# Kernel tuning notes

Hardware: AMD Instinct MI355X
Metric: run time of the kernel (lower is better)

The kernel has to match this reference:

```python
import jax, jax.numpy as jnp
from jax import lax
import numpy as np

D_MODEL = 1024
BATCH = 4
SEQ = 4096
DEPTH = 4

D_MIX = D_MODEL
MIX_CHUNK = 128
SPATIAL_CHUNK = 128
M_WIDTH = 3 * D_MODEL // 8
M_HEADS = 4
M_HEAD_DIM = M_WIDTH // M_HEADS
M_CONV = 4
M_BLOCK = 4
M_NBLOCKS = M_WIDTH // M_BLOCK
R_WIDTH = 3 * D_MODEL // 8
R_HEADS = 6
R_HEAD_DIM = R_WIDTH // R_HEADS
ROPE_THETA = 10000.0
G_WIDTH = D_MIX - M_WIDTH - R_WIDTH
G_GROUPS = 4
G_GROUP_DIM = G_WIDTH // G_GROUPS
D_FF = 4 * D_MODEL
EPS = 1e-6
IN_SIZES = (M_WIDTH, M_WIDTH, M_HEADS, M_HEADS, R_WIDTH, R_WIDTH, R_WIDTH, R_WIDTH, G_WIDTH, G_WIDTH)
N_IN = 2 * M_WIDTH + 2 * M_HEADS + 4 * R_WIDTH + 2 * G_WIDTH


def rmsnorm(x, g):
    xf = x.astype(jnp.float32)
    y = xf * lax.rsqrt(jnp.mean(jnp.square(xf), axis=-1, keepdims=True) + EPS)
    return (y * g.astype(jnp.float32)).astype(x.dtype)


def causal_depthwise_conv(x, w, b):
    k_w = w.shape[0]
    s = x.shape[1]
    xp = jnp.pad(x, ((0, 0), (k_w - 1, 0), (0, 0)))
    return sum(xp[:, j:j + s] * w[j] for j in range(k_w)) + b


def rotary(x):
    s, d = x.shape[1], x.shape[3]
    half = d // 2
    pos = jnp.arange(s, dtype=jnp.float32)
    freqs = ROPE_THETA ** (-jnp.arange(half, dtype=jnp.float32) / half)
    ang = pos[:, None] * freqs[None, :]
    cos = jnp.cos(ang)[None, :, None, :]
    sin = jnp.sin(ang)[None, :, None, :]
    xf = x.astype(jnp.float32)
    x1, x2 = xf[..., :half], xf[..., half:]
    return jnp.concatenate([x1 * cos - x2 * sin, x2 * cos + x1 * sin], axis=-1)


def to_chunks(x, chunk):
    b, s = x.shape[0], x.shape[1]
    xc = x.astype(jnp.float32).reshape((b, s // chunk, chunk) + x.shape[2:])
    perm = (0, 3, 1, 2) + tuple(range(4, xc.ndim))
    return xc.transpose(perm)


def from_chunks(x):
    b, h, nc, l, d = x.shape
    return x.transpose(0, 2, 3, 1, 4).reshape(b, nc * l, h, d)


def mlstm_chunkwise(q, k, v, i_pre, f_pre):
    d = q.shape[-1]
    l = MIX_CHUNK
    qc = to_chunks(q, l)
    kc = to_chunks(k, l) * (d ** -0.5)
    vc = to_chunks(v, l)
    ig = to_chunks(i_pre, l)
    logf = jax.nn.log_sigmoid(to_chunks(f_pre, l))
    bcum = jnp.cumsum(logf, axis=-1)
    b_end = bcum[..., -1]
    causal = jnp.tril(jnp.ones((l, l), dtype=bool))
    dmat = jnp.where(causal, bcum[..., :, None] - bcum[..., None, :] + ig[..., None, :], -jnp.inf)
    w_end = b_end[..., None] - bcum + ig
    a_c = jnp.max(w_end, axis=-1)
    e_end = jnp.exp(w_end - a_c[..., None])
    c_chunk = jnp.einsum('bhcl,bhcld,bhcle->bhcde', e_end, kc, vc)
    n_chunk = jnp.einsum('bhcl,bhcld->bhcd', e_end, kc)

    def step(carry, inp):
        c_st, n_st, m_st = carry
        be, ac, cc, nc = inp
        m_new = jnp.maximum(be + m_st, ac)
        s_old = jnp.exp(be + m_st - m_new)
        s_new = jnp.exp(ac - m_new)
        c_new = s_old[..., None, None] * c_st + s_new[..., None, None] * cc
        n_new = s_old[..., None] * n_st + s_new[..., None] * nc
        return (c_new, n_new, m_new), (c_st, n_st, m_st)

    bsz, h = qc.shape[0], qc.shape[1]
    init = (jnp.zeros((bsz, h, d, d), jnp.float32), jnp.zeros((bsz, h, d), jnp.float32),
            jnp.zeros((bsz, h), jnp.float32))
    xs = (jnp.moveaxis(b_end, 2, 0), jnp.moveaxis(a_c, 2, 0),
          jnp.moveaxis(c_chunk, 2, 0), jnp.moveaxis(n_chunk, 2, 0))
    _, (c_prev, n_prev, m_prev) = lax.scan(step, init, xs)
    c_prev = jnp.moveaxis(c_prev, 0, 2)
    n_prev = jnp.moveaxis(n_prev, 0, 2)
    m_prev = jnp.moveaxis(m_prev, 0, 2)

    inter_log = bcum + m_prev[..., None]
    m_t = jnp.maximum(inter_log, jnp.max(dmat, axis=-1))
    s_inter = jnp.exp(inter_log - m_t)
    wts = jnp.exp(dmat - m_t[..., None])
    scores = jnp.einsum('bhcld,bhcsd->bhcls', qc, kc) * wts
    num = (jnp.einsum('bhcls,bhcse->bhcle', scores, vc)
           + s_inter[..., None] * jnp.einsum('bhcld,bhcde->bhcle', qc, c_prev))
    den = jnp.sum(scores, axis=-1) + s_inter * jnp.einsum('bhcld,bhcd->bhcl', qc, n_prev)
    hout = num / jnp.maximum(jnp.abs(den), jnp.exp(-m_t))[..., None]
    return from_chunks(hout)


def retention_chunkwise(q, k, v):
    h, d = q.shape[2], q.shape[3]
    l = MIX_CHUNK
    qc = to_chunks(q, l)
    kc = to_chunks(k, l) * (d ** -0.5)
    vc = to_chunks(v, l)
    log_gamma = jnp.log(1.0 - 2.0 ** (-5.0 - jnp.arange(h, dtype=jnp.float32)))
    pos = jnp.arange(l, dtype=jnp.float32)
    causal = jnp.tril(jnp.ones((l, l), dtype=bool))
    rel = jnp.where(causal, pos[:, None] - pos[None, :], 0.0)
    decay = jnp.where(causal, jnp.exp(rel[None] * log_gamma[:, None, None]), 0.0)
    scores = jnp.einsum('bhcld,bhcsd->bhcls', qc, kc) * decay[None, :, None]
    intra = jnp.einsum('bhcls,bhcse->bhcle', scores, vc)
    zeta = jnp.exp((l - 1.0 - pos)[None, :] * log_gamma[:, None])
    kv_chunk = jnp.einsum('bhcld,bhcle,hl->bhcde', kc, vc, zeta)
    chunk_decay = jnp.exp(l * log_gamma)[None, :, None, None]

    def step(r_st, kv):
        return chunk_decay * r_st + kv, r_st

    bsz = qc.shape[0]
    _, r_prev = lax.scan(step, jnp.zeros((bsz, h, d, d), jnp.float32), jnp.moveaxis(kv_chunk, 2, 0))
    r_prev = jnp.moveaxis(r_prev, 0, 2)
    xi = jnp.exp((pos + 1.0)[None, :] * log_gamma[:, None])
    cross = jnp.einsum('bhcld,bhcde->bhcle', qc, r_prev) * xi[None, :, None, :, None]
    return from_chunks(intra + cross)


def chunked_spatial_gating(u, v, w_s, b_s):
    bsz, s, g, e = v.shape
    l = SPATIAL_CHUNK
    causal = jnp.tril(jnp.ones((l, l), dtype=bool))
    w = jnp.where(causal[None], w_s, 0.0).astype(v.dtype)
    vc = v.reshape(bsz, s // l, l, g, e)
    mixed = jnp.einsum('gts,bcsge->bctge', w, vc) + b_s.T.astype(v.dtype)[None, None, :, :, None]
    return u * mixed.reshape(bsz, s, g, e)


def hybrid_mixer(h, w_in, m_conv_w, m_conv_b, m_wq, m_wk, m_wv, m_i_bias, m_f_bias, m_norm_g,
                 m_skip, r_norm_g, g_norm_g, g_ws, g_bs, w_out):
    bsz, s, _ = h.shape
    dt = h.dtype
    proj = h @ w_in
    split_at = list(np.cumsum(IN_SIZES)[:-1])
    m_x, m_z, m_i, m_f, r_q, r_k, r_v, r_g, g_u, g_v = jnp.split(proj, split_at, axis=-1)

    x_c = jax.nn.silu(causal_depthwise_conv(m_x, m_conv_w, m_conv_b))
    xc_b = x_c.reshape(bsz, s, M_NBLOCKS, M_BLOCK)
    xm_b = m_x.reshape(bsz, s, M_NBLOCKS, M_BLOCK)
    q = jnp.einsum('bsni,nij->bsnj', xc_b, m_wq).reshape(bsz, s, M_HEADS, M_HEAD_DIM)
    k = jnp.einsum('bsni,nij->bsnj', xc_b, m_wk).reshape(bsz, s, M_HEADS, M_HEAD_DIM)
    v = jnp.einsum('bsni,nij->bsnj', xm_b, m_wv).reshape(bsz, s, M_HEADS, M_HEAD_DIM)
    hm = mlstm_chunkwise(q, k, v, m_i + m_i_bias, m_f + m_f_bias)
    hm = rmsnorm(hm, m_norm_g.reshape(M_HEADS, M_HEAD_DIM)).reshape(bsz, s, M_WIDTH).astype(dt)
    out_m = (hm + m_skip * x_c) * jax.nn.silu(m_z)

    rq = rotary(r_q.reshape(bsz, s, R_HEADS, R_HEAD_DIM))
    rk = rotary(r_k.reshape(bsz, s, R_HEADS, R_HEAD_DIM))
    hr = retention_chunkwise(rq, rk, r_v.reshape(bsz, s, R_HEADS, R_HEAD_DIM))
    hr = rmsnorm(hr, r_norm_g.reshape(R_HEADS, R_HEAD_DIM)).reshape(bsz, s, R_WIDTH).astype(dt)
    out_r = hr * jax.nn.silu(r_g)

    gu = jax.nn.gelu(g_u)
    gv = rmsnorm(jax.nn.gelu(g_v), g_norm_g)
    out_g = chunked_spatial_gating(gu.reshape(bsz, s, G_GROUPS, G_GROUP_DIM),
                                   gv.reshape(bsz, s, G_GROUPS, G_GROUP_DIM),
                                   g_ws, g_bs).reshape(bsz, s, G_WIDTH)

    return jnp.concatenate([out_m, out_r, out_g], axis=-1) @ w_out


def setup_inputs(seed: int = 0) -> dict:
    key = jax.random.key(seed)
    ks = jax.random.split(key, 24)
    f32 = jnp.float32

    def nrm(k, shape, scale):
        return jax.random.normal(k, shape, f32) * scale

    def gain(k, shape):
        return 1.0 + 0.05 * jax.random.normal(k, shape, f32)

    x = jax.random.normal(ks[0], (BATCH, SEQ, D_MODEL), f32)
    norm_mix_g = gain(ks[1], (DEPTH, D_MODEL))
    w_in = nrm(ks[2], (DEPTH, D_MODEL, N_IN), D_MODEL ** -0.5)
    m_conv_w = nrm(ks[3], (DEPTH, M_CONV, M_WIDTH), M_CONV ** -0.5)
    m_conv_b = nrm(ks[4], (DEPTH, M_WIDTH), 0.02)
    m_wq = nrm(ks[5], (DEPTH, M_NBLOCKS, M_BLOCK, M_BLOCK), M_BLOCK ** -0.5)
    m_wk = nrm(ks[6], (DEPTH, M_NBLOCKS, M_BLOCK, M_BLOCK), M_BLOCK ** -0.5)
    m_wv = nrm(ks[7], (DEPTH, M_NBLOCKS, M_BLOCK, M_BLOCK), M_BLOCK ** -0.5)
    m_i_bias = nrm(ks[8], (DEPTH, M_HEADS), 0.1)
    m_f_bias = (jnp.linspace(3.0, 6.0, M_HEADS, dtype=f32)[None, :]
                + nrm(ks[9], (DEPTH, M_HEADS), 0.1))
    m_norm_g = gain(ks[10], (DEPTH, M_WIDTH))
    m_skip = gain(ks[11], (DEPTH, M_WIDTH))
    r_norm_g = gain(ks[12], (DEPTH, R_WIDTH))
    g_norm_g = gain(ks[13], (DEPTH, G_WIDTH))
    g_ws = nrm(ks[14], (DEPTH, G_GROUPS, SPATIAL_CHUNK, SPATIAL_CHUNK), SPATIAL_CHUNK ** -0.5)
    g_bs = gain(ks[15], (DEPTH, G_GROUPS, SPATIAL_CHUNK))
    w_out = nrm(ks[16], (DEPTH, D_MIX, D_MODEL), D_MIX ** -0.5)
    norm_ff_g = gain(ks[17], (DEPTH, D_MODEL))
    w_ff1 = nrm(ks[18], (DEPTH, D_MODEL, D_FF), D_MODEL ** -0.5)
    w_ff2 = nrm(ks[19], (DEPTH, D_FF, D_MODEL), D_FF ** -0.5)
    final_norm_g = gain(ks[20], (D_MODEL,))
    return {"x": x, "norm_mix_g": norm_mix_g, "w_in": w_in, "m_conv_w": m_conv_w,
            "m_conv_b": m_conv_b, "m_wq": m_wq, "m_wk": m_wk, "m_wv": m_wv,
            "m_i_bias": m_i_bias, "m_f_bias": m_f_bias, "m_norm_g": m_norm_g,
            "m_skip": m_skip, "r_norm_g": r_norm_g, "g_norm_g": g_norm_g,
            "g_ws": g_ws, "g_bs": g_bs, "w_out": w_out, "norm_ff_g": norm_ff_g,
            "w_ff1": w_ff1, "w_ff2": w_ff2, "final_norm_g": final_norm_g}


def reference(x, norm_mix_g, w_in, m_conv_w, m_conv_b, m_wq, m_wk, m_wv, m_i_bias, m_f_bias,
              m_norm_g, m_skip, r_norm_g, g_norm_g, g_ws, g_bs, w_out, norm_ff_g, w_ff1, w_ff2,
              final_norm_g):
    for layer in range(DEPTH):
        h = rmsnorm(x, norm_mix_g[layer])
        x = x + hybrid_mixer(h, w_in[layer], m_conv_w[layer], m_conv_b[layer], m_wq[layer],
                             m_wk[layer], m_wv[layer], m_i_bias[layer], m_f_bias[layer],
                             m_norm_g[layer], m_skip[layer], r_norm_g[layer], g_norm_g[layer],
                             g_ws[layer], g_bs[layer], w_out[layer])
        h2 = rmsnorm(x, norm_ff_g[layer])
        x = x + jnp.square(jax.nn.relu(h2 @ w_ff1[layer])) @ w_ff2[layer]
    return rmsnorm(x, final_norm_g)
```

## Files before the change

### kernel.hip

```cpp
#define EPI_BATCH 1
#include <hip/hip_runtime.h>
#include <hip/hip_cooperative_groups.h>
#include <cstdio>
#include <cstdint>
namespace cg = cooperative_groups;
namespace pg8 {
#define PG8_LAS __attribute__((address_space(3)))
typedef unsigned short bf16_t;
typedef short bf16x8 __attribute__((ext_vector_type(8)));
typedef float f32x4 __attribute__((ext_vector_type(4)));
typedef unsigned u32x4 __attribute__((ext_vector_type(4)));
constexpr int BM = 256, BK = 64, HALF = 128, HTB = HALF * BK * 2  , STAGE_BYTES = 8 * HTB, NXCD = 8, WGM = 8;

__host__ __device__ __forceinline__ int lds_byte(int r, int c) { const int st = (r >> 4) * 2 + (c >> 5), rr = r & 15, cc = c & 31, ob = rr * 64 + cc * 2; return st * 1024 + (ob ^ (((ob >> 9) & 1) << 5)); }
__host__ __device__ __forceinline__ void stage_rc(int b, int& R, int& C) { const int st = b / 1024, sb = b % 1024, swz = sb ^ (((sb >> 9) & 1) << 5); R = (st >> 1) * 16 + swz / 64; C = (st & 1) * 32 + (swz % 64) / 2; }
__host__ __device__ __forceinline__ int perm32(int rho) { const int n = rho >> 4, i = rho & 15; return 8 * (i >> 2) + 4 * n + (i & 3); }

struct Unit { int pm, pn; };
struct Gemm { const bf16_t* A; const bf16_t* Bt; int M, N, K; };

struct StaticOrder {
    int nM, nN, nwg, G, c;
    __host__ __device__ void init(int M, int N, int G_, int c_) { nM = M / BM; nN = N / BM; nwg = nM * nN; G = G_; c = c_; }
    __host__ __device__ bool next(int i, Unit& u) const {
        const long L = (long)i * G + c; if (L >= nwg) return false;
        int wgid = (int)L; { const int q = nwg / NXCD, r = nwg % NXCD, xcd = wgid % NXCD, off = wgid / NXCD; wgid = (xcd < r ? xcd * (q + 1) : r * (q + 1) + (xcd - r) * q) + off; }
        const int nig = WGM * nN, gid = wgid / nig, fm = gid * WGM, gsz = (nM - fm) < WGM ? (nM - fm) : WGM;
        u.pm = fm + ((wgid % nig) % gsz); u.pn = (wgid % nig) / gsz; return true;
    }
    __device__ __forceinline__ void a_ready(const Unit&) const {}
    __device__ __forceinline__ void done(const Unit&) const {}
};

__device__ __forceinline__ unsigned cvt_pk_bf16(float lo, float hi) { unsigned r; asm volatile("v_cvt_pk_bf16_f32 %0, %1, %2" : "=v"(r) : "v"(lo), "v"(hi)); return r; }
typedef float f32x2 __attribute__((ext_vector_type(2)));
template <int ACT> struct EpiBf16 {
    static constexpr bool PERM = true, AFTER_DRAIN = false;
    bf16_t* O; int ldc;
    __device__ __forceinline__ void operator()(const f32x4 (&acc)[2][2][4][2], const Unit& u, int wr, int wc, int fr, int fq) const {
        const int row0 = u.pm * BM + wr * 64 + fr; const int col0 = u.pn * BM + wc * 32 + 8 * fq;
#pragma unroll
        for (int ai = 0; ai < 2; ++ai)
#pragma unroll
            for (int m = 0; m < 4; ++m) { bf16_t* rowp = O + (size_t)(row0 + ai * HALF + m * 16) * ldc + col0;
#pragma unroll
                for (int bj = 0; bj < 2; ++bj) { f32x4 v0 = acc[ai][bj][m][0], v1 = acc[ai][bj][m][1];
                    if (ACT == 2) {
#pragma unroll
                        for (int e = 0; e < 4; ++e) { float a = fmaxf(v0[e], 0.f), b = fmaxf(v1[e], 0.f); v0[e] = a * a; v1[e] = b * b; } }
                    u32x4 w; w.x = cvt_pk_bf16(v0[0], v0[1]); w.y = cvt_pk_bf16(v0[2], v0[3]); w.z = cvt_pk_bf16(v1[0], v1[1]); w.w = cvt_pk_bf16(v1[2], v1[3]);
                    *(u32x4*)(rowp + bj * HALF) = w; } }
    }
};
// ... 507 lines not shown
        }
    }
}
template <bool FULL>
__device__ __forceinline__ void mlstm_stage_compute(const MStage& R, ldsp XC, ldsp Q, ldsp K, ldsp VT, const LAS float* eend, int tid) {
    if (tid < 384) {
        const int blk = tid % 24, rg = tid / 24, l0 = rg * 8;
        f32x4 xm[11];
#pragma unroll
        for (int r = 0; r < 11; ++r) xm[r] = (f32x4){bflo(R.xr[r].x), bfhi(R.xr[r].x), bflo(R.xr[r].y), bfhi(R.xr[r].y)};
        const float kscale = 0.10206207261596575f;
        unsigned vpk[4][4], kpk[4][4];
        float vprev[4], kprev[4];
#pragma unroll
        for (int li = 0; li < 8; ++li) {
            f32x4 xc = R.cb;
#pragma unroll
            for (int j = 0; j < 4; ++j) xc = xc + R.cw[j] * xm[li + j];
            { const f32x2 s01 = silu2((f32x2){xc.x, xc.y}), s23 = silu2((f32x2){xc.z, xc.w}); xc = (f32x4){s01.x, s01.y, s23.x, s23.y}; }
            const f32x4 xr = xm[li + 3];
            f32x4 kk = (xc.x * R.wk[0] + xc.y * R.wk[1]) + (xc.z * R.wk[2] + xc.w * R.wk[3]);
            const f32x4 vv = (xr.x * R.wv[0] + xr.y * R.wv[1]) + (xr.z * R.wv[2] + xr.w * R.wv[3]);
            const int l = l0 + li;
            if (FULL) {
                const f32x4 qq = (xc.x * R.wq[0] + xc.y * R.wq[1]) + (xc.z * R.wq[2] + xc.w * R.wq[3]);
                kk = kk * kscale;
                *(LAS v2u*)(XC + l * 192 + blk * 8) = (v2u){pk2(xc.x, xc.y), pk2(xc.z, xc.w)};
                *(LAS v2u*)(Q + l * 208 + blk * 8) = (v2u){pk2(qq.x, qq.y), pk2(qq.z, qq.w)};
                *(LAS v2u*)(K + l * 208 + blk * 8) = (v2u){pk2(kk.x, kk.y), pk2(kk.z, kk.w)};
            } else {
                kk = kk * (kscale * eend[l]);
            }
            if (li & 1) {
#pragma unroll
                for (int jj = 0; jj < 4; ++jj) { vpk[jj][li >> 1] = pk2(vprev[jj], vv[jj]); if (!FULL) kpk[jj][li >> 1] = pk2(kprev[jj], kk[jj]); }
            } else {
#pragma unroll
                for (int jj = 0; jj < 4; ++jj) { vprev[jj] = vv[jj]; kprev[jj] = kk[jj]; }
            }
        }
#pragma unroll
        for (int jj = 0; jj < 4; ++jj) {
            *(LAS v4u*)(VT + (blk * 4 + jj) * 272 + l0 * 2) = (v4u){vpk[jj][0], vpk[jj][1], vpk[jj][2], vpk[jj][3]};
            if (!FULL) *(LAS v4u*)(K + (blk * 4 + jj) * 272 + l0 * 2) = (v4u){kpk[jj][0], kpk[jj][1], kpk[jj][2], kpk[jj][3]};
        }
    }
}

__device__ __forceinline__ void fill_vt_tail(ldsp VT, int tid) {
    if (tid < 384) return;
    const int i = tid - 384;
#pragma unroll
    for (int r = 0; r < 2; ++r) { const int idx = i + 128 * r;
        const int row = idx >> 4, c16 = idx & 15; const unsigned w = row == 0 ? 0x3f803f80u : 0u;
        *(LAS v4u*)(VT + (96 + row) * 272 + c16 * 16) = (v4u){w, w, w, w}; }
}

__device__ __forceinline__ void phaseC_mlstm(ArgsP a, int L, int item, ldsp lds, int tid, int lane, int wave) {
    const int bh = item >> 5, c = item & 31, b = bh >> 2, h = bh & 3;
    const int t0 = b * SEQ + c * 128, s0 = c * 128;
    ldsp EKT = lds, VT = lds + 26112;
    LAS float* eend = (LAS float*)(lds + 56576);
    const float* gates = (const float*)(a->ws + WS_GATES);
    float* scal = (float*)(a->ws + WS_SCAL);
    float i0 = 0.f, i1 = 0.f, f0 = 0.f, f1 = 0.f;
    if (wave == 7) { const float* gp = gates + (size_t)(t0 + 2 * lane) * 8; i0 = gp[h]; f0 = gp[4 + h]; i1 = gp[8 + h]; f1 = gp[12 + h]; }
    MStage R; mlstm_stage_load<false>(a, L, h, t0, s0, tid, R);
    if (wave == 7) {
        float b0, b1; gates_cumsum(f0, f1, b0, b1, lane);
        const float b_end = __shfl(b1, 63);
        const float w0 = b_end - b0 + i0, w1 = b_end - b1 + i1;
        float mx = fmaxf(w0, w1);
#pragma unroll
        for (int o = 1; o < 64; o <<= 1) mx = fmaxf(mx, __shfl_xor(mx, o));
        eend[2 * lane] = __expf(w0 - mx); eend[2 * lane + 1] = __expf(w1 - mx);
        if (lane == 0) { scal[item] = b_end; scal[512 + item] = mx; }
    }
    fill_vt_tail(VT, tid);
    __syncthreads();
    mlstm_stage_compute<false>(R, lds, lds, EKT, VT, eend, tid);
    __syncthreads();
    float* st = (float*)(a->ws + WS_MST) + (size_t)item * NE_M;
    const int fr = lane & 15, fq = lane >> 4;
    for (int tile = wave; tile < 42; tile += 8) {
        const int et = tile / 6, dt = tile % 6;
        f32x4 acc = {0.f, 0.f, 0.f, 0.f};
#pragma unroll
        for (int ks = 0; ks < 4; ++ks) {
            const bf16x8 av = *(const LAS bf16x8*)(VT + (et * 16 + fr) * 272 + ks * 64 + fq * 16);
            const bf16x8 bv = *(const LAS bf16x8*)(EKT + (dt * 16 + fr) * 272 + ks * 64 + fq * 16);
            acc = MFMA16(av, bv, acc);
        }
#pragma unroll
        for (int j = 0; j < 4; ++j) { const int e = et * 16 + fq * 4 + j; if (e < 97) st[e * 96 + dt * 16 + fr] = acc[j]; }
    }
    __syncthreads();
}

__device__ __forceinline__ float ret_log_gamma(int h) { return __logf(1.f - exp2f(-5.f - (float)h)); }

__device__ __forceinline__ void rotary16(const bf16* rowp, const float* cs, const float* sn, int j0, float scale, v4u& o1, v4u& o2) {
    const v4u u1 = *(const v4u*)(rowp + j0), u2 = *(const v4u*)(rowp + 32 + j0);
    const f32x4 c0 = *(const f32x4*)(cs + j0), c1 = *(const f32x4*)(cs + j0 + 4), s0 = *(const f32x4*)(sn + j0), s1 = *(const f32x4*)(sn + j0 + 4);
    float x1[8] = {bflo(u1.x), bfhi(u1.x), bflo(u1.y), bfhi(u1.y), bflo(u1.z), bfhi(u1.z), bflo(u1.w), bfhi(u1.w)};
    float x2[8] = {bflo(u2.x), bfhi(u2.x), bflo(u2.y), bfhi(u2.y), bflo(u2.z), bfhi(u2.z), bflo(u2.w), bfhi(u2.w)};
    float cc[8] = {c0.x, c0.y, c0.z, c0.w, c1.x, c1.y, c1.z, c1.w}, ss[8] = {s0.x, s0.y, s0.z, s0.w, s1.x, s1.y, s1.z, s1.w};
    float y1[8], y2[8];
// ... 61 lines not shown
#pragma unroll
        for (int i = 0; i < 8; ++i) { const v4u u = *(const v4u*)(vp + part * 64 + i * 8); const unsigned w[4] = {u.x, u.y, u.z, u.w};
#pragma unroll
            for (int q = 0; q < 4; ++q) { const f32x2 g = gelu2((f32x2){bflo(w[q]), bfhi(w[q])}); ss += g.x * g.x + g.y * g.y; } }
        ss += __shfl_xor(ss, 1); ss += __shfl_xor(ss, 2);
        const float rstd = rsqrtf(ss * (1.f / 256.f) + EPS);
        const float* gn = a->in[I_GNG] + (size_t)L * 256 + g * 64 + part * 16;
#pragma unroll
        for (int i = 0; i < 2; ++i) { const v4u u = *(const v4u*)(vp + g * 64 + part * 16 + i * 8); const unsigned w[4] = {u.x, u.y, u.z, u.w}; unsigned o[4];
#pragma unroll
            for (int q = 0; q < 4; ++q) { const f32x2 g = gelu2((f32x2){bflo(w[q]), bfhi(w[q])}) * rstd; o[q] = pk2(g.x * gn[i * 8 + 2 * q], g.y * gn[i * 8 + 2 * q + 1]); }
            store_T8(GVT, part * 16 + i * 8, 272, l, (v4u){o[0], o[1], o[2], o[3]}); }
    }
    {
        const float* wsrc = a->in[I_GWS] + ((size_t)L * 4 + g) * 128 * 128;
#pragma unroll
        for (int i = 0; i < 8; ++i) { const int idx4 = tid + 512 * i, t = idx4 >> 5, s4 = (idx4 & 31) * 4;
            f32x4 w = *(const f32x4*)(wsrc + (size_t)t * 128 + s4);
            if (s4 + 0 > t) w.x = 0.f; if (s4 + 1 > t) w.y = 0.f; if (s4 + 2 > t) w.z = 0.f; if (s4 + 3 > t) w.w = 0.f;
            *(LAS v2u*)(W + t * 272 + s4 * 2) = (v2u){pk2(w.x, w.y), pk2(w.z, w.w)}; }
    }
    __syncthreads();
    const int fr = lane & 15, fq = lane >> 4;
    const float* bs = a->in[I_GBS] + ((size_t)L * 4 + g) * 128;
    float bbv[4]; unsigned short uv[4][4];
#pragma unroll
    for (int j = 0; j < 4; ++j) { bbv[j] = bs[wave * 16 + fq * 4 + j];
#pragma unroll
        for (int n = 0; n < 4; ++n) uv[j][n] = proj[(size_t)(t0 + wave * 16 + fq * 4 + j) * NP + PC_GU + g * 64 + n * 16 + fr]; }
    f32x4 acc[4];
#pragma unroll
    for (int n = 0; n < 4; ++n) acc[n] = (f32x4){0.f, 0.f, 0.f, 0.f};
#pragma unroll
    for (int ks = 0; ks < 4; ++ks) {
        if (ks * 32 <= wave * 16 + 15) {
            const bf16x8 av = *(const LAS bf16x8*)(W + (wave * 16 + fr) * 272 + ks * 64 + fq * 16);
#pragma unroll
            for (int n = 0; n < 4; ++n) { const bf16x8 bv = *(const LAS bf16x8*)(GVT + (n * 16 + fr) * 272 + ks * 64 + fq * 16); acc[n] = MFMA16(av, bv, acc[n]); }
        }
    }
#pragma unroll
    for (int j = 0; j < 4; ++j) { const int t = wave * 16 + fq * 4 + j; const float bb = bbv[j];
#pragma unroll
        for (int n = 0; n < 4; n += 2) { const int e = n * 16 + fr;
            const f32x2 gu = gelu2((f32x2){bf2f(uv[j][n]), bf2f(uv[j][n + 1])});
            cat[(size_t)(t0 + t) * DM + CAT_G + g * 64 + e] = f2bf(gu.x * (acc[n][j] + bb));
            cat[(size_t)(t0 + t) * DM + CAT_G + g * 64 + e + 16] = f2bf(gu.y * (acc[n + 1][j] + bb)); } }
    __syncthreads();
}

__device__ __forceinline__ void phaseD(ArgsP a, ldsp lds, int tid) {
    LAS float* so = (LAS float*)lds; LAS float* sn = so + 512;
    float* scal = (float*)(a->ws + WS_SCAL);
    const int gt = blockIdx.x * NTHR + tid, NT = gridDim.x * NTHR;
    constexpr int TOT_M = 16 * NE_M, TOT_R = 24 * NE_R;
    float v0[32]; float* p0 = nullptr; int bh0 = 0; float dec0 = 0.f; const bool m0 = gt < TOT_M;
    if (m0) { bh0 = gt / NE_M; p0 = (float*)(a->ws + WS_MST) + (size_t)bh0 * NCH * NE_M + (gt - bh0 * NE_M);
#pragma unroll
        for (int c = 0; c < 32; ++c) v0[c] = p0[(size_t)c * NE_M];
    } else if (gt < TOT_M + TOT_R) { const int j = gt - TOT_M; bh0 = j >> 12; dec0 = __expf(128.f * ret_log_gamma(bh0 % 6)); p0 = (float*)(a->ws + WS_RST) + (size_t)bh0 * NCH * NE_R + (j & 4095);
#pragma unroll
        for (int c = 0; c < 32; ++c) v0[c] = p0[(size_t)c * NE_R];
    }
    if (tid < 16) {
        float be[32], ac[32];
#pragma unroll
        for (int c = 0; c < 32; ++c) { be[c] = scal[tid * 32 + c]; ac[c] = scal[512 + tid * 32 + c]; }
        float m = 0.f;
#pragma unroll
        for (int c = 0; c < 32; ++c) { const float mn = fmaxf(be[c] + m, ac[c]); so[tid * 32 + c] = __expf(be[c] + m - mn); sn[tid * 32 + c] = __expf(ac[c] - mn);
            if (blockIdx.x == 0) scal[1024 + tid * 32 + c] = m; m = mn; }
    }
    __syncthreads();
    if (p0 != nullptr) {
        float st = 0.f;
        if (m0) {
#pragma unroll
            for (int c = 0; c < 32; ++c) { p0[(size_t)c * NE_M] = st; st = so[bh0 * 32 + c] * st + sn[bh0 * 32 + c] * v0[c]; }
        } else {
#pragma unroll
            for (int c = 0; c < 32; ++c) { p0[(size_t)c * NE_R] = st; st = dec0 * st + v0[c]; }
        }
    }
    for (int idx = gt + NT; idx < TOT_M + TOT_R; idx += NT) {
        float v[32];
        if (idx < TOT_M) {
            const int bh = idx / NE_M, e = idx - bh * NE_M;
            float* p = (float*)(a->ws + WS_MST) + (size_t)bh * NCH * NE_M + e;
#pragma unroll
            for (int c = 0; c < 32; ++c) v[c] = p[(size_t)c * NE_M];
            float st = 0.f;
#pragma unroll
            for (int c = 0; c < 32; ++c) { p[(size_t)c * NE_M] = st; st = so[bh * 32 + c] * st + sn[bh * 32 + c] * v[c]; }
        } else {
            const int j = idx - TOT_M, bh = j >> 12, e = j & 4095, h = bh % 6;
            const float dec = __expf(128.f * ret_log_gamma(h));
            float* p = (float*)(a->ws + WS_RST) + (size_t)bh * NCH * NE_R + e;
#pragma unroll
            for (int c = 0; c < 32; ++c) v[c] = p[(size_t)c * NE_R];
            float st = 0.f;
#pragma unroll
            for (int c = 0; c < 32; ++c) { p[(size_t)c * NE_R] = st; st = dec * st + v[c]; }
        }
    }
    __syncthreads();
}

__device__ __forceinline__ void phaseE_mlstm(ArgsP a, int L, int item, ldsp lds, int tid, int lane, int wave) {
    const int bh = item >> 5, c = item & 31, b = bh >> 2, h = bh & 3;
    const int t0 = b * SEQ + c * 128, s0 = c * 128;
    ldsp XC = lds, Q = lds + 24576, K = lds + 51200, VT = lds + 77824, SC = lds + 108288, CT = SC;
    LAS float* fl = (LAS float*)(lds + 143104);
    LAS float* bcum = fl, *gsv = fl + 256, *mmv = fl + 384;
    const float* gates = (const float*)(a->ws + WS_GATES);
    const float* scal = (const float*)(a->ws + WS_SCAL);
    const bf16* proj = (const bf16*)(a->ws + WS_PROJ);
    bf16* cat = (bf16*)(a->ws + WS_CAT);
    const float m_prev = scal[1024 + item];
    float i0 = 0.f, i1 = 0.f, f0 = 0.f, f1 = 0.f;
    if (wave == 7) { const float* gp = gates + (size_t)(t0 + 2 * lane) * 8; i0 = gp[h]; f0 = gp[4 + h]; i1 = gp[8 + h]; f1 = gp[12 + h]; }
    MStage R; mlstm_stage_load<true>(a, L, h, t0, s0, tid, R);
    f32x4 ctv[6];
    {   const float* st = (const float*)(a->ws + WS_MST) + (size_t)item * NE_M;
#pragma unroll
        for (int i = 0; i < 6; ++i) { const int idx4 = tid + 512 * i, e = idx4 / 24, d4 = (idx4 % 24) * 4;
            ctv[i] = (f32x4){0.f, 0.f, 0.f, 0.f}; if (e < 97) ctv[i] = *(const f32x4*)(st + e * 96 + d4); } }
    if (wave == 7) {
        float b0, b1; gates_cumsum(f0, f1, b0, b1, lane);
        const float g0 = i0 - b0, g1 = i1 - b1; float p0, p1; gates_prefmax(g0, g1, p0, p1, lane);
        bcum[2 * lane] = b0; bcum[2 * lane + 1] = b1; gsv[2 * lane] = g0; gsv[2 * lane + 1] = g1;
        mmv[2 * lane] = fmaxf(m_prev, p0); mmv[2 * lane + 1] = fmaxf(m_prev, p1);
    }
    mlstm_stage_compute<true>(R, XC, Q, K, VT, nullptr, tid);
    fill_vt_tail(VT, tid);
#pragma unroll
    for (int i = 0; i < 6; ++i) { const int idx4 = tid + 512 * i, e = idx4 / 24, d4 = (idx4 % 24) * 4;
        if (idx4 < 112 * 24) *(LAS v2u*)(CT + e * 208 + d4 * 2) = (v2u){pk2(ctv[i].x, ctv[i].y), pk2(ctv[i].z, ctv[i].w)}; }
// ... 28 lines not shown
#pragma unroll
    for (int st = 0; st < 8; ++st) {
        if (st <= (wave | 1)) {
            const int s = st * 16 + fr; const float gsl = gsv[s];
#pragma unroll
            for (int j = 0; j < 4; ++j) { const int l = wave * 16 + fq * 4 + j;
                const float wgt = (s <= l) ? __expf(gsl - mmr[j]) : 0.f;
                *(LAS unsigned short*)(SC + l * 272 + s * 2) = f2bf(sacc[st][j] * wgt); }
        }
    }
    asm volatile("" ::: "memory");
    f32x4 acc1[7];
#pragma unroll
    for (int n = 0; n < 7; ++n) acc1[n] = (f32x4){0.f, 0.f, 0.f, 0.f};
#pragma unroll
    for (int ks = 0; ks < 4; ++ks) {
        if (ks * 2 <= wave) {
            const bf16x8 av = *(const LAS bf16x8*)(SC + (wave * 16 + fr) * 272 + ks * 64 + fq * 16);
#pragma unroll
            for (int n = 0; n < 7; ++n) { const bf16x8 bv = *(const LAS bf16x8*)(VT + (n * 16 + fr) * 272 + ks * 64 + fq * 16); acc1[n] = MFMA16(av, bv, acc1[n]); }
        }
    }
#pragma unroll
    for (int i = 0; i < 3; ++i) { const int q = lane + 64 * i, r = q / 12, cc = q % 12; *(LAS v4u*)(Q + (wave * 16 + r) * 208 + cc * 16) = zc[i]; }
#pragma unroll
    for (int j = 0; j < 4; ++j) {
        const int l = wave * 16 + fq * 4 + j;
        const float sint = __expf(m_prev - mmr[j]);
        float den = acc1[6][j] + sint * acc2[6][j];
        den = __shfl(den, lane & 48);
        const float flo = __expf(-(bcum[l] + mmr[j]));
        const float inv = fast_rcp(fmaxf(fabsf(den), flo));
        float hv[6]; float ss = 0.f;
#pragma unroll
        for (int n = 0; n < 6; ++n) { hv[n] = (acc1[n][j] + sint * acc2[n][j]) * inv; ss += hv[n] * hv[n]; }
        ss += __shfl_xor(ss, 1); ss += __shfl_xor(ss, 2); ss += __shfl_xor(ss, 4); ss += __shfl_xor(ss, 8);
        const float rstd = rsqrtf(ss * (1.f / 96.f) + EPS);
#pragma unroll
        for (int n = 0; n < 6; n += 2) { const int e = n * 16 + fr;
            const float xc0 = bf2f(*(const LAS unsigned short*)(XC + l * 192 + e * 2)), xc1 = bf2f(*(const LAS unsigned short*)(XC + l * 192 + (e + 16) * 2));
            const f32x2 sz = silu2((f32x2){bf2f(*(const LAS unsigned short*)(Q + l * 208 + e * 2)), bf2f(*(const LAS unsigned short*)(Q + l * 208 + (e + 16) * 2))});
            *(LAS unsigned short*)(SC + l * 272 + e * 2) = f2bf((hv[n] * rstd * gcol[n] + scol[n] * xc0) * sz.x);
            *(LAS unsigned short*)(SC + l * 272 + (e + 16) * 2) = f2bf((hv[n + 1] * rstd * gcol[n + 1] + scol[n + 1] * xc1) * sz.y); }
    }
#pragma unroll
    for (int i = 0; i < 3; ++i) { const int q = lane + 64 * i, r = q / 12, cc = q % 12;
        *(v4u*)(cat + (size_t)(t0 + wave * 16 + r) * DM + h * 96 + cc * 8) = *(const LAS v4u*)(SC + (wave * 16 + r) * 272 + cc * 16); }
    __syncthreads();
}

__device__ __forceinline__ void phaseE_ret(ArgsP a, int L, int item, ldsp lds, int tid, int lane, int wave) {
    const int bh = item >> 5, c = item & 31, b = bh / 6, h = bh % 6;
    const int t0 = b * SEQ + c * 128, s0 = c * 128;
    ldsp Q = lds, K = lds + 18432, VT = lds + 36864, SC = lds + 54272, RT = lds + 89088;
    const bf16* proj = (const bf16*)(a->ws + WS_PROJ);
    const float* rope = (const float*)(a->ws + WS_ROPE);
    bf16* cat = (bf16*)(a->ws + WS_CAT);
    const float lg = ret_log_gamma(h);
    {
        const int l = tid >> 2, jc = tid & 3, j0 = jc * 8;
        const float* cs = rope + (size_t)(s0 + l) * 32; const float* sn = rope + 4096 * 32 + (size_t)(s0 + l) * 32;
        v4u o1, o2;
        rotary16(proj + (size_t)(t0 + l) * NP + PC_RQ + h * 64, cs, sn, j0, 1.f, o1, o2);
        *(LAS v4u*)(Q + l * 144 + j0 * 2) = o1; *(LAS v4u*)(Q + l * 144 + (32 + j0) * 2) = o2;
        rotary16(proj + (size_t)(t0 + l) * NP + PC_RK + h * 64, cs, sn, j0, 0.125f, o1, o2);
        *(LAS v4u*)(K + l * 144 + j0 * 2) = o1; *(LAS v4u*)(K + l * 144 + (32 + j0) * 2) = o2;
        const bf16* vp = proj + (size_t)(t0 + l) * NP + PC_RV + h * 64 + jc * 16;
        const v4u v0 = *(const v4u*)vp, v1 = *(const v4u*)(vp + 8);
        store_T8(VT, jc * 16, 272, l, v0); store_T8(VT, jc * 16 + 8, 272, l, v1);
        const float* st = (const float*)(a->ws + WS_RST) + (size_t)item * NE_R;
#pragma unroll
        for (int i = 0; i < 2; ++i) { const int idx4 = tid + 512 * i, e = idx4 >> 4, d4 = (idx4 & 15) * 4;
            const f32x4 w = *(const f32x4*)(st + e * 64 + d4);
            *(LAS v2u*)(RT + e * 144 + d4 * 2) = (v2u){pk2(w.x, w.y), pk2(w.z, w.w)}; }
    }
    __syncthreads();
    const int fr = lane & 15, fq = lane >> 4;
    const float* rng = a->in[I_RNG] + (size_t)L * 384 + h * 64;
    float gcol[4];
#pragma unroll
    for (int n = 0; n < 4; ++n) gcol[n] = rng[n * 16 + fr];
    v4u gc[2];
#pragma unroll
    for (int i = 0; i < 2; ++i) { const int q = lane + 64 * i, r = q >> 3, cc = q & 7; gc[i] = *(const v4u*)(proj + (size_t)(t0 + wave * 16 + r) * NP + PC_RG + h * 64 + cc * 8); }
    bf16x8 aq[2];
#pragma unroll
    for (int ks = 0; ks < 2; ++ks) aq[ks] = *(const LAS bf16x8*)(Q + (wave * 16 + fr) * 144 + ks * 64 + fq * 16);
    f32x4 acc2[4];
#pragma unroll
    for (int n = 0; n < 4; ++n) { acc2[n] = (f32x4){0.f, 0.f, 0.f, 0.f};
#pragma unroll
        for (int ks = 0; ks < 2; ++ks) { const bf16x8 bv = *(const LAS bf16x8*)(RT + (n * 16 + fr) * 144 + ks * 64 + fq * 16); acc2[n] = MFMA16(aq[ks], bv, acc2[n]); } }
    f32x4 sacc[8];
#pragma unroll
    for (int st = 0; st < 8; ++st) { sacc[st] = (f32x4){0.f, 0.f, 0.f, 0.f};
        if (st <= wave) {
#pragma unroll
            for (int ks = 0; ks < 2; ++ks) { const bf16x8 bv = *(const LAS bf16x8*)(K + (st * 16 + fr) * 144 + ks * 64 + fq * 16); sacc[st] = MFMA16(aq[ks], bv, sacc[st]); } } }
    float rowf[4];
#pragma unroll
    for (int j = 0; j < 4; ++j) rowf[j] = __expf((float)(fq * 4 + j - fr) * lg);
#pragma unroll
    for (int st = 0; st < 8; ++st) {
        if (st <= (wave | 1)) {
            const int s = st * 16 + fr; const float tf = __expf((float)((wave - st) * 16) * lg);
#pragma unroll
            for (int j = 0; j < 4; ++j) { const int l = wave * 16 + fq * 4 + j;
                const float wgt = (s <= l) ? rowf[j] * tf : 0.f;
                *(LAS unsigned short*)(SC + l * 272 + s * 2) = f2bf(sacc[st][j] * wgt); }
        }
    }
    asm volatile("" ::: "memory");
    f32x4 acc1[4];
#pragma unroll
    for (int n = 0; n < 4; ++n) acc1[n] = (f32x4){0.f, 0.f, 0.f, 0.f};
#pragma unroll
    for (int ks = 0; ks < 4; ++ks) {
        if (ks * 2 <= wave) {
            const bf16x8 av = *(const LAS bf16x8*)(SC + (wave * 16 + fr) * 272 + ks * 64 + fq * 16);
#pragma unroll
            for (int n = 0; n < 4; ++n) { const bf16x8 bv = *(const LAS bf16x8*)(VT + (n * 16 + fr) * 272 + ks * 64 + fq * 16); acc1[n] = MFMA16(av, bv, acc1[n]); }
        }
    }
#pragma unroll
    for (int i = 0; i < 2; ++i) { const int q = lane + 64 * i, r = q >> 3, cc = q & 7; *(LAS v4u*)(Q + (wave * 16 + r) * 144 + cc * 16) = gc[i]; }
#pragma unroll
    for (int j = 0; j < 4; ++j) {
        const int l = wave * 16 + fq * 4 + j;
        const float xi = __expf((float)(l + 1) * lg);
        float hv[4]; float ss = 0.f;
#pragma unroll
        for (int n = 0; n < 4; ++n) { hv[n] = acc1[n][j] + xi * acc2[n][j]; ss += hv[n] * hv[n]; }
        ss += __shfl_xor(ss, 1); ss += __shfl_xor(ss, 2); ss += __shfl_xor(ss, 4); ss += __shfl_xor(ss, 8);
        const float rstd = rsqrtf(ss * (1.f / 64.f) + EPS);
#pragma unroll
        for (int n = 0; n < 4; n += 2) { const int e = n * 16 + fr;
            const f32x2 sg = silu2((f32x2){bf2f(*(const LAS unsigned short*)(Q + l * 144 + e * 2)), bf2f(*(const LAS unsigned short*)(Q + l * 144 + (e + 16) * 2))});
            *(LAS unsigned short*)(SC + l * 272 + e * 2) = f2bf(hv[n] * rstd * gcol[n] * sg.x);
            *(LAS unsigned short*)(SC + l * 272 + (e + 16) * 2) = f2bf(hv[n + 1] * rstd * gcol[n + 1] * sg.y); }
    }
#pragma unroll
    for (int i = 0; i < 2; ++i) { const int q = lane + 64 * i, r = q >> 3, cc = q & 7;
        *(v4u*)(cat + (size_t)(t0 + wave * 16 + r) * DM + CAT_R + h * 64 + cc * 8) = *(const LAS v4u*)(SC + (wave * 16 + r) * 272 + cc * 16); }
    __syncthreads();
}


template <int MODE, int PER>
__device__ __forceinline__ void gemv4_item(const LAS float* A, const float* W, int ldw, int ncol0, int nvalid, int kb, float* out, int ldo, int ocol0, LAS float* red, int tid) {
    constexpr int klen = PER * 16, CH = PER < 32 ? PER : 32;
    const int kq = tid >> 5, c = tid & 31, k0 = kq * PER;
// ... 38 lines not shown
    LAS float* XC = (LAS float*)lds, *XM = XC + 384, *Qs = XC + 768, *Ks = XC + 1152, *Vs = XC + 1536;
    const float* projP = (const float*)(a->ws + WS_PROJP); float* catP = (float*)(a->ws + WS_CATP);
    {
        const float* p = projP + (size_t)b * N_IN; float* o = catP + (size_t)b * DM;
        if (tid < 384) { const float x = p[tid]; XM[tid] = x; XC[tid] = silu_f(a->in[I_CONVW][(size_t)L * 4 * 384 + 3 * 384 + tid] * x + a->in[I_CONVB][(size_t)L * 384 + tid]); }
        __syncthreads();
        if (tid < 384) { const int nb = tid >> 2, j = tid & 3; float q = 0.f, k = 0.f, v = 0.f;
#pragma unroll
            for (int i = 0; i < 4; ++i) { const size_t wi = ((size_t)L * 96 + nb) * 16 + i * 4 + j; q += XC[nb * 4 + i] * a->in[I_WQ][wi]; k += XC[nb * 4 + i] * a->in[I_WK][wi]; v += XM[nb * 4 + i] * a->in[I_WV][wi]; }
            Qs[tid] = q; Ks[tid] = k * 0.10206207261596575f; Vs[tid] = v; }
        __syncthreads();
        if (wave < 4) {
            const int h = wave; const int d0 = h * 96 + lane, d1 = h * 96 + 64 + lane; const bool two = lane < 32;
            float s = Qs[d0] * Ks[d0] + (two ? Qs[d1] * Ks[d1] : 0.f); s = wave_sum(s);
            const float ig = p[768 + h] + a->in[I_IB][L * 4 + h], f = p[772 + h] + a->in[I_FB][L * 4 + h];
            const float logf = fminf(f, 0.f) - __logf(1.f + __expf(-fabsf(f)));
            const float mt = fmaxf(logf, ig), wts = __expf(ig - mt), den = s * wts, inv = 1.f / fmaxf(fabsf(den), __expf(-mt));
            const float h0 = den * Vs[d0] * inv, h1 = two ? den * Vs[d1] * inv : 0.f;
            const float rstd = rsqrtf(wave_sum(h0 * h0 + h1 * h1) * (1.f / 96.f) + EPS);
            const float* mg = a->in[I_MNG] + (size_t)L * 384; const float* sk = a->in[I_SKIP] + (size_t)L * 384;
            o[d0] = (h0 * rstd * mg[d0] + sk[d0] * XC[d0]) * silu_f(p[384 + d0]);
            if (two) o[d1] = (h1 * rstd * mg[d1] + sk[d1] * XC[d1]) * silu_f(p[384 + d1]);
        } else {
            for (int h = wave - 4; h < 6; h += 4) { const int d = h * 64 + lane;
                const float s = wave_sum(p[776 + d] * p[1160 + d]) * 0.125f; const float val = s * p[1544 + d];
                const float rstd = rsqrtf(wave_sum(val * val) * (1.f / 64.f) + EPS);
                o[CAT_R + d] = val * rstd * a->in[I_RNG][(size_t)L * 384 + d] * silu_f(p[1928 + d]); }
        }
        if (wave < 4) {
            const int g = wave; float gl[4]; float ss = 0.f;
#pragma unroll
            for (int i = 0; i < 4; ++i) { gl[i] = gelu_tanh(p[2568 + lane + 64 * i]); ss += gl[i] * gl[i]; }
            const float rstd = rsqrtf(wave_sum(ss) * (1.f / 256.f) + EPS);
            float gv = 0.f;
#pragma unroll
            for (int i = 0; i < 4; ++i) if (i == g) gv = gl[i];
            gv = gv * rstd * a->in[I_GNG][(size_t)L * 256 + g * 64 + lane];
            const float w00 = a->in[I_GWS][((size_t)L * 4 + g) * 128 * 128], b0 = a->in[I_GBS][((size_t)L * 4 + g) * 128];
            o[CAT_G + g * 64 + lane] = gelu_tanh(p[2312 + g * 64 + lane]) * (w00 * gv + b0);
        }
        __syncthreads();
    }
}

__global__ void __launch_bounds__(NTHR, 2) fwd_kernel(Args a_unused) {
    extern __shared__ __attribute__((aligned(16))) unsigned char lds_raw[];
    cg::grid_group grid = cg::this_grid();
    ldsp lds = (ldsp)lds_raw;
#define PHASE_BEGIN() int tid_o = threadIdx.x; asm volatile("" : "+v"(tid_o)); const int tid = tid_o, lane = tid & 63, wave = __builtin_amdgcn_readfirstlane(tid >> 6); (void)lane; (void)wave; \
    ArgsP a = (ArgsP)__builtin_amdgcn_kernarg_segment_ptr(); asm volatile("" : "+s"(a)); unsigned char* ws = a->ws; (void)ws; const int G = gridDim.x; (void)G;
    volatile LAS unsigned* MISC = (volatile LAS unsigned*)(lds + LDS_BYTES - 64);
    if (threadIdx.x < 16) MISC[threadIdx.x] = 0u;
    __syncthreads();
    XcdBarrier bar;
    { ArgsP a = (ArgsP)__builtin_amdgcn_kernarg_segment_ptr(); bar = xcd_barrier_post((unsigned*)(a->ws + WS_CTL), MISC); }
#define GRID_SYNC() xcd_barrier(bar)

    {
        PHASE_BEGIN();
        float* rope = (float*)(ws + WS_ROPE);
        for (int idx = blockIdx.x * NTHR + tid; idx < 4096 * 32; idx += G * NTHR) {
            const int pos = idx >> 5, j = idx & 31;
            const float freq = exp2f(-(float)j * (13.287712379549449f / 32.f));
            const double ang = (double)pos * (double)freq;
            double rev = ang * 0.15915494309189535; rev -= __builtin_rint(rev);
            const float fr = (float)rev;
            rope[idx] = __builtin_amdgcn_cosf(fr); rope[4096 * 32 + idx] = __builtin_amdgcn_sinf(fr);
        }
        {
            const int gw = blockIdx.x * NWAVES + wave, NGW = G * NWAVES;
            const float* x = a->in[I_X]; bf16* xb = (bf16*)(ws + WS_H); float* ssq = (float*)(ws + WS_SSQ);
            for (int m0 = gw; m0 < MTOK; m0 += 4 * NGW) {
                f32x4 v[4][4];
#pragma unroll
                for (int r = 0; r < 4; ++r) { const int m = m0 + r * NGW; if (m < MTOK) { const f32x4* xr = (const f32x4*)(x + (size_t)m * DM) + lane;
#pragma unroll
                    for (int j = 0; j < 4; ++j) v[r][j] = xr[64 * j]; } }
#pragma unroll
                for (int r = 0; r < 4; ++r) { const int m = m0 + r * NGW; if (m < MTOK) { float ss = 0.f;
#pragma unroll
                    for (int j = 0; j < 4; ++j) ss += (v[r][j].x * v[r][j].x + v[r][j].y * v[r][j].y) + (v[r][j].z * v[r][j].z + v[r][j].w * v[r][j].w);
                    ss = wave_sum(ss);
                    unsigned long long* o8 = (unsigned long long*)(xb + (size_t)m * DM) + lane;
#pragma unroll
                    for (int j = 0; j < 4; ++j) o8[64 * j] = (unsigned long long)pk2(v[r][j].x, v[r][j].y) | ((unsigned long long)pk2(v[r][j].z, v[r][j].w) << 32);
                    if (lane < 16) ssq[(size_t)m * 16 + lane] = lane == 0 ? ss : 0.f; } }
            }
        }
        convert_weights(a, 0, 0, lds, lane, wave);
        if (blockIdx.x == 0) { float* xP = (float*)(ws + WS_XP); for (int i = tid; i < 4 * DM; i += NTHR) xP[i] = a->in[I_X][(size_t)(i >> 10) * SEQ * DM + (i & 1023)]; }
    }
    { ArgsP a = (ArgsP)__builtin_amdgcn_kernarg_segment_ptr(); asm volatile("" : "+s"(a)); if (a->ws == nullptr) grid.sync(); }
    GRID_SYNC();

    for (int L = 0; L < DEPTH; ++L) {
        if ((int)blockIdx.x < 89) {
            PHASE_BEGIN();
            const float* xP = (const float*)(ws + WS_XP);
            LAS float* Ap = (LAS float*)(lds + 100352); LAS float* red = (LAS float*)(lds + 116736);
            precise_norm_to_lds(L == 0 ? a->in[I_X] : xP, L == 0 ? (size_t)SEQ * DM : (size_t)DM, a->in[I_NMG] + (size_t)L * DM, Ap, lane, wave);
            { const int cg_ = (int)blockIdx.x;
                gemv4_item<0, 64>(Ap, a->in[I_WIN] + (size_t)L * DM * N_IN, N_IN, cg_ * 32, cg_ == 88 ? 8 : 32, 0, (float*)(ws + WS_PROJP), N_IN, cg_ * 32, red, tid); }
        }
        {
            PHASE_BEGIN();
            const size_t wb = (L & 1) ? WS_WBUF1 : 0;
            pg8::Gemm g{(const bf16*)(ws + WS_H), (const bf16*)(ws + wb + WS_WIN), MTOK, NPAD, DM}; pg8::StaticOrder S; S.init(MTOK, NPAD, G, (int)blockIdx.x);
            pg8::EpiScaledBf16<0> E{(bf16*)(ws + WS_PROJ), NP, (const float*)(ws + WS_SSQ), 11, (float*)(ws + WS_GATES), a->in[I_IB] + L * 4, a->in[I_FB] + L * 4};
            for (int rep = 0; rep < 1 + XREP_B; ++rep) pg8::gemm_phase<pg8::EpiScaledBf16<0>, pg8::StaticOrder, GEMM_ALIGN, GEMM_SP2>(lds, g, S, E);
// ... 110 lines not shown
```

Baseline: 2.422 ms.

## Batch epilogues, simplify scan phase, alias retention LDS, rebuild barrier state per sync

Raises EPI_BATCH from 1 to 4 so epilogue work is processed in larger batches. Removes the early prefetch of the first state-scan element in phaseD so that pass becomes one plain grid-stride loop. Points the retention RT buffer at the SC region, with an added __syncthreads, to cut LDS footprint. Rebuilds the barrier descriptor at each grid sync instead of keeping it live in registers, and pins a constant in a VGPR. Together these aim to lower register and LDS pressure, at the cost of losing the load-latency overlap in phaseD and adding a block barrier.

```diff
diff --git a/kernel.hip b/kernel.hip
--- a/kernel.hip
+++ b/kernel.hip
@@ -1,4 +1,4 @@
-#define EPI_BATCH 1
+#define EPI_BATCH 4
 #include <hip/hip_runtime.h>
 #include <hip/hip_cooperative_groups.h>
 #include <cstdio>
@@ -612,7 +612,7 @@
     const int i = tid - 384;
 #pragma unroll
     for (int r = 0; r < 2; ++r) { const int idx = i + 128 * r;
-        const int row = idx >> 4, c16 = idx & 15; const unsigned w = row == 0 ? 0x3f803f80u : 0u;
+        const int row = idx >> 4, c16 = idx & 15; unsigned w = row == 0 ? 0x3f803f80u : 0u; asm volatile("" : "+v"(w));
         *(LAS v4u*)(VT + (96 + row) * 272 + c16 * 16) = (v4u){w, w, w, w}; }
 }
 
@@ -780,37 +780,19 @@
 __device__ __forceinline__ void phaseD(ArgsP a, ldsp lds, int tid) {
     LAS float* so = (LAS float*)lds; LAS float* sn = so + 512;
     float* scal = (float*)(a->ws + WS_SCAL);
+    if (tid < 16) {
+        float be[32], ac[32];
+#pragma unroll
+        for (int c = 0; c < 32; ++c) { be[c] = scal[tid * 32 + c]; ac[c] = scal[512 + tid * 32 + c]; }
+        float m = 0.f;
+#pragma unroll
+        for (int c = 0; c < 32; ++c) { const float mn = fmaxf(be[c] + m, ac[c]); so[tid * 32 + c] = __expf(be[c] + m - mn); sn[tid * 32 + c] = __expf(ac[c] - mn);
+            if (blockIdx.x == 0) scal[1024 + tid * 32 + c] = m; m = mn; }
+    }
+    __syncthreads();
     const int gt = blockIdx.x * NTHR + tid, NT = gridDim.x * NTHR;
     constexpr int TOT_M = 16 * NE_M, TOT_R = 24 * NE_R;
-    float v0[32]; float* p0 = nullptr; int bh0 = 0; float dec0 = 0.f; const bool m0 = gt < TOT_M;
-    if (m0) { bh0 = gt / NE_M; p0 = (float*)(a->ws + WS_MST) + (size_t)bh0 * NCH * NE_M + (gt - bh0 * NE_M);
-#pragma unroll
-        for (int c = 0; c < 32; ++c) v0[c] = p0[(size_t)c * NE_M];
-    } else if (gt < TOT_M + TOT_R) { const int j = gt - TOT_M; bh0 = j >> 12; dec0 = __expf(128.f * ret_log_gamma(bh0 % 6)); p0 = (float*)(a->ws + WS_RST) + (size_t)bh0 * NCH * NE_R + (j & 4095);
-#pragma unroll
-        for (int c = 0; c < 32; ++c) v0[c] = p0[(size_t)c * NE_R];
-    }
-    if (tid < 16) {
-        float be[32], ac[32];
-#pragma unroll
-        for (int c = 0; c < 32; ++c) { be[c] = scal[tid * 32 + c]; ac[c] = scal[512 + tid * 32 + c]; }
-        float m = 0.f;
-#pragma unroll
-        for (int c = 0; c < 32; ++c) { const float mn = fmaxf(be[c] + m, ac[c]); so[tid * 32 + c] = __expf(be[c] + m - mn); sn[tid * 32 + c] = __expf(ac[c] - mn);
-            if (blockIdx.x == 0) scal[1024 + tid * 32 + c] = m; m = mn; }
-    }
-    __syncthreads();
-    if (p0 != nullptr) {
-        float st = 0.f;
-        if (m0) {
-#pragma unroll
-            for (int c = 0; c < 32; ++c) { p0[(size_t)c * NE_M] = st; st = so[bh0 * 32 + c] * st + sn[bh0 * 32 + c] * v0[c]; }
-        } else {
-#pragma unroll
-            for (int c = 0; c < 32; ++c) { p0[(size_t)c * NE_R] = st; st = dec0 * st + v0[c]; }
-        }
-    }
-    for (int idx = gt + NT; idx < TOT_M + TOT_R; idx += NT) {
+    for (int idx = gt; idx < TOT_M + TOT_R; idx += NT) {
         float v[32];
         if (idx < TOT_M) {
             const int bh = idx / NE_M, e = idx - bh * NE_M;
@@ -945,7 +927,7 @@
 __device__ __forceinline__ void phaseE_ret(ArgsP a, int L, int item, ldsp lds, int tid, int lane, int wave) {
     const int bh = item >> 5, c = item & 31, b = bh / 6, h = bh % 6;
     const int t0 = b * SEQ + c * 128, s0 = c * 128;
-    ldsp Q = lds, K = lds + 18432, VT = lds + 36864, SC = lds + 54272, RT = lds + 89088;
+    ldsp Q = lds, K = lds + 18432, VT = lds + 36864, SC = lds + 54272, RT = SC;
     const bf16* proj = (const bf16*)(a->ws + WS_PROJ);
     const float* rope = (const float*)(a->ws + WS_ROPE);
     bf16* cat = (bf16*)(a->ws + WS_CAT);
@@ -990,6 +972,7 @@
         if (st <= wave) {
 #pragma unroll
             for (int ks = 0; ks < 2; ++ks) { const bf16x8 bv = *(const LAS bf16x8*)(K + (st * 16 + fr) * 144 + ks * 64 + fq * 16); sacc[st] = MFMA16(aq[ks], bv, sacc[st]); } } }
+    __syncthreads();
     float rowf[4];
 #pragma unroll
     for (int j = 0; j < 4; ++j) rowf[j] = __expf((float)(fq * 4 + j - fr) * lg);
@@ -1134,9 +1117,9 @@
     volatile LAS unsigned* MISC = (volatile LAS unsigned*)(lds + LDS_BYTES - 64);
     if (threadIdx.x < 16) MISC[threadIdx.x] = 0u;
     __syncthreads();
-    XcdBarrier bar;
-    { ArgsP a = (ArgsP)__builtin_amdgcn_kernarg_segment_ptr(); bar = xcd_barrier_post((unsigned*)(a->ws + WS_CTL), MISC); }
-#define GRID_SYNC() xcd_barrier(bar)
+    { ArgsP a = (ArgsP)__builtin_amdgcn_kernarg_segment_ptr(); (void)xcd_barrier_post((unsigned*)(a->ws + WS_CTL), MISC); }
+#define GRID_SYNC() do { ArgsP a_b = (ArgsP)__builtin_amdgcn_kernarg_segment_ptr(); asm volatile("" : "+s"(a_b)); XcdBarrier bar_; bar_.bar = (unsigned*)(a_b->ws + WS_CTL); bar_.x = xb_xcc_id(); \
+        bar_.st = (volatile LAS unsigned*)(lds + LDS_BYTES - 64); xcd_barrier(bar_); } while (0)
 
     {
         PHASE_BEGIN();
```

Measured after the change: 2.395 ms. Within noise of the previous version (-1.1%).
